# Optimization experiments

Measured on AMD Instinct MI355X. Metric: run time of the kernel, lower is better.

## Reference

```python
import jax, jax.numpy as jnp
from jax import lax
import numpy as np

D_MODEL = 4096
BATCH = 1
SEQ = 16384
DEPTH = 4

A_HEADS = 4
A_V_DIM = D_MODEL // 8
A_QK_DIM = A_V_DIM // 2
A_QK = A_HEADS * A_QK_DIM
A_WIDTH = A_HEADS * A_V_DIM
A_CHUNK = 64
CONV_WIDTH = 4
B_HEAD_DIM = 128
B_HEADS = 8
B_WIDTH = B_HEADS * B_HEAD_DIM
Q_BLOCK = 128
POOL_WINDOWS = (2, 4, 8, 16)
C_GROUPS = 4
C_WIDTH = D_MODEL
C_GROUP_DIM = C_WIDTH // C_GROUPS

EVEN_SPLITS = (2 * A_QK, A_WIDTH, A_WIDTH, A_WIDTH, A_HEADS, A_HEADS,
               B_WIDTH, B_WIDTH, B_WIDTH, B_WIDTH)
EVEN_IN = sum(EVEN_SPLITS)
EVEN_MIX = A_WIDTH + B_WIDTH
ODD_IN = 2 * C_WIDTH

DEEPNORM_ALPHA = (2 * DEPTH) ** 0.25
DEEPNORM_BETA = (8 * DEPTH) ** -0.25
LN_EPS = 1e-5


def layer_norm(x, g, b):
    xf = x.astype(jnp.float32)
    mu = xf.mean(-1, keepdims=True)
    var = jnp.square(xf - mu).mean(-1, keepdims=True)
    return ((xf - mu) * lax.rsqrt(var + LN_EPS) * g + b).astype(x.dtype)


def head_norm(h, w):
    mu = h.mean(-1, keepdims=True)
    var = jnp.square(h - mu).mean(-1, keepdims=True)
    return (h - mu) * lax.rsqrt(var + LN_EPS) * w


def causal_dwconv(x, w):
    K = w.shape[0]
    S = x.shape[1]
    xp = jnp.pad(x, ((0, 0), (K - 1, 0), (0, 0)))
    return sum(w[j] * xp[:, j:j + S] for j in range(K))


def mlstm_chunkwise(q, k, v, log_i, log_f):
    f32 = jnp.float32
    Bsz, S, H, dk = q.shape
    dv = v.shape[-1]
    L = A_CHUNK
    NC = S // L
    q = q.astype(f32) * dk ** -0.5

    def chunks(a):
        return a.astype(f32).reshape(Bsz, NC, L, H, -1).transpose(1, 0, 3, 2, 4)

    def gchunks(a):
        return a.astype(f32).reshape(Bsz, NC, L, H).transpose(1, 0, 3, 2)

    causal = jnp.tril(jnp.ones((L, L), dtype=bool))

    def step(carry, inp):
        C, n, m = carry
        qc, kc, vc, li, lf = inp
        b = jnp.cumsum(lf, axis=-1)
        dmat = jnp.where(causal, b[..., :, None] - b[..., None, :] + li[..., None, :], -jnp.inf)
        inter = b + m[..., None]
        m_t = jnp.maximum(inter, dmat.max(-1))
        w_intra = jnp.exp(dmat - m_t[..., None])
        s_intra = jnp.einsum('bhtd,bhsd->bhts', qc, kc) * w_intra
        w_inter = jnp.exp(inter - m_t)
        num = (jnp.einsum('bhts,bhsv->bhtv', s_intra, vc)
               + w_inter[..., None] * jnp.einsum('bhtd,bhdv->bhtv', qc, C))
        den = s_intra.sum(-1) + w_inter * jnp.einsum('bhtd,bhd->bht', qc, n)
        den = jnp.maximum(jnp.abs(den), jnp.exp(-m_t))
        h = num / den[..., None]
        b_last = b[..., -1]
        wdec = b_last[..., None] - b + li
        m_new = jnp.maximum(b_last + m, wdec.max(-1))
        ws = jnp.exp(wdec - m_new[..., None])
        carry_decay = jnp.exp(b_last + m - m_new)
        C_new = carry_decay[..., None, None] * C + jnp.einsum('bhs,bhsd,bhsv->bhdv', ws, kc, vc)
        n_new = carry_decay[..., None] * n + jnp.einsum('bhs,bhsd->bhd', ws, kc)
        return (C_new, n_new, m_new), h

    init = (jnp.zeros((Bsz, H, dk, dv), f32), jnp.zeros((Bsz, H, dk), f32),
            jnp.zeros((Bsz, H), f32))
    _, h = lax.scan(step, init, (chunks(q), chunks(k), chunks(v), gchunks(log_i), gchunks(log_f)))
    return h.transpose(1, 0, 3, 2, 4).reshape(Bsz, S, H, dv)


def stick_breaking(q, k, v):
    f32 = jnp.float32
    Bsz, S, H, dh = q.shape
    NQB = S // Q_BLOCK
    qt = (q.astype(f32) * dh ** -0.5).transpose(0, 2, 1, 3)
    kt = k.astype(f32).transpose(0, 2, 1, 3)
    vt = v.astype(f32).transpose(0, 2, 1, 3)
    ar = jnp.arange(Q_BLOCK)
    diag_mask = ar[None, :] < ar[:, None]
    outs = []
    for i in range(NQB):
        start, end = i * Q_BLOCK, (i + 1) * Q_BLOCK
        mask = jnp.concatenate([jnp.ones((Q_BLOCK, start), dtype=bool), diag_mask], axis=1)
        z = jnp.einsum('bhqd,bhsd->bhqs', qt[:, :, start:end], kt[:, :, :end])
        ls = jax.nn.log_sigmoid(z)
        log_keep = jnp.where(mask, ls - z, 0.0)
        between = lax.cumsum(log_keep, axis=3, reverse=True) - log_keep
        weights = jnp.where(mask, jnp.exp(ls + between), 0.0)
        outs.append(jnp.einsum('bhqs,bhsd->bhqd', weights, vt[:, :, :end]))
    out = jnp.concatenate(outs, axis=2)
    return out.transpose(0, 2, 1, 3).reshape(Bsz, S, H * dh)


def even_mixer(u, w_in, conv_w, igate_b, fgate_b, head_norm_w, w_out):
    f32 = jnp.float32
    Bsz, S, _ = u.shape
    p = u @ w_in
    idx = np.cumsum(EVEN_SPLITS)[:-1].tolist()
    qkA, vA, oA, zA, iA, fA, qB, kB, vB, zB = jnp.split(p, idx, axis=-1)
    qkA = jax.nn.silu(causal_dwconv(qkA, conv_w))
    qA, kA = jnp.split(qkA, 2, axis=-1)
    log_i = iA.astype(f32) + igate_b
    log_f = jax.nn.log_sigmoid(fA.astype(f32) + fgate_b)
    hA = mlstm_chunkwise(qA.reshape(Bsz, S, A_HEADS, A_QK_DIM),
                         kA.reshape(Bsz, S, A_HEADS, A_QK_DIM),
                         vA.reshape(Bsz, S, A_HEADS, A_V_DIM), log_i, log_f)
    hA = jax.nn.sigmoid(oA.astype(f32)).reshape(Bsz, S, A_HEADS, A_V_DIM) * hA
    hA = head_norm(hA, head_norm_w.reshape(A_HEADS, A_V_DIM)).reshape(Bsz, S, A_WIDTH)
    hA = hA * jax.nn.silu(zA.astype(f32))
    hB = stick_breaking(qB.reshape(Bsz, S, B_HEADS, B_HEAD_DIM),
                        kB.reshape(Bsz, S, B_HEADS, B_HEAD_DIM),
                        vB.reshape(Bsz, S, B_HEADS, B_HEAD_DIM))
    hB = hB * jax.nn.silu(zB.astype(f32))
    mix = jnp.concatenate([hA, hB], axis=-1).astype(u.dtype)
    return mix @ w_out


def pool_mixer(u, w_in, pool_w, pool_b, pool_scale, w_out):
    f32 = jnp.float32
    Bsz, S, _ = u.shape
    p = u @ w_in
    v, z = jnp.split(p, 2, axis=-1)
    vg = v.astype(f32).reshape(Bsz, S, C_GROUPS, C_GROUP_DIM)
    csum = jnp.concatenate([jnp.zeros_like(vg[:, :1]), jnp.cumsum(vg, axis=1)], axis=1)
    pos = jnp.arange(1, S + 1, dtype=f32)
    groups = []
    for g, w in enumerate(POOL_WINDOWS):
        cg = csum[:, :, g]
        lag = jnp.concatenate([jnp.zeros_like(cg[:, :w - 1]), cg[:, :S + 1 - w]], axis=1)
        mean = (cg[:, 1:] - lag) / jnp.minimum(pos, w)[None, :, None]
        groups.append(mean - vg[:, :, g])
    pooled = jnp.stack(groups, axis=2)
    mixed = jnp.einsum('bsgc,gcd->bsgd', pooled, pool_w.astype(f32)) + pool_b
    h = mixed.reshape(Bsz, S, C_WIDTH) * pool_scale * jax.nn.silu(z.astype(f32))
    return h.astype(u.dtype) @ w_out


def _even_params(ks, l):
    D = D_MODEL
    return {
        'ada_w_%d' % l: jax.random.normal(next(ks), (D, 3 * D)) * (0.2 * D ** -0.5),
        'ada_b_%d' % l: jax.random.normal(next(ks), (3 * D,)) * 0.01,
        'w_in_%d' % l: jax.random.normal(next(ks), (D, EVEN_IN)) * D ** -0.5,
        'conv_w_%d' % l: jax.random.normal(next(ks), (CONV_WIDTH, 2 * A_QK)) * CONV_WIDTH ** -0.5,
        'igate_b_%d' % l: jax.random.normal(next(ks), (A_HEADS,)) * 0.1,
        'fgate_b_%d' % l: 3.0 + jnp.linspace(0.0, 3.0, A_HEADS) + jax.random.normal(next(ks), (A_HEADS,)) * 0.1,
        'head_norm_w_%d' % l: 1.0 + jax.random.normal(next(ks), (A_WIDTH,)) * 0.02,
        'w_out_%d' % l: jax.random.normal(next(ks), (EVEN_MIX, D)) * (EVEN_MIX ** -0.5 * DEEPNORM_BETA),
        'ln_g_%d' % l: 1.0 + jax.random.normal(next(ks), (D,)) * 0.02,
        'ln_b_%d' % l: jax.random.normal(next(ks), (D,)) * 0.02,
    }


def _odd_params(ks, l):
    D = D_MODEL
    return {
        'ada_w_%d' % l: jax.random.normal(next(ks), (D, 3 * D)) * (0.2 * D ** -0.5),
        'ada_b_%d' % l: jax.random.normal(next(ks), (3 * D,)) * 0.01,
        'w_in_%d' % l: jax.random.normal(next(ks), (D, ODD_IN)) * D ** -0.5,
        'pool_w_%d' % l: jax.random.normal(next(ks), (C_GROUPS, C_GROUP_DIM, C_GROUP_DIM)) * C_GROUP_DIM ** -0.5,
        'pool_b_%d' % l: jax.random.normal(next(ks), (C_GROUPS, C_GROUP_DIM)) * 0.02,
        'pool_scale_%d' % l: 1.0 + jax.random.normal(next(ks), (C_WIDTH,)) * 0.1,
        'w_out_%d' % l: jax.random.normal(next(ks), (C_WIDTH, D)) * (C_WIDTH ** -0.5 * DEEPNORM_BETA),
        'ln_g_%d' % l: 1.0 + jax.random.normal(next(ks), (D,)) * 0.02,
        'ln_b_%d' % l: jax.random.normal(next(ks), (D,)) * 0.02,
    }


def setup_inputs(seed: int = 0) -> dict:
    key = jax.random.key(seed)
    ks = iter(jax.random.split(key, 64))
    params = {
        'x': jax.random.normal(next(ks), (BATCH, SEQ, D_MODEL), dtype=jnp.float32),
        'c': jax.random.normal(next(ks), (BATCH, D_MODEL), dtype=jnp.float32),
    }
    for l in range(DEPTH):
        params.update(_even_params(ks, l) if l % 2 == 0 else _odd_params(ks, l))
    return params


def reference(x, c,
              ada_w_0, ada_b_0, w_in_0, conv_w_0, igate_b_0, fgate_b_0, head_norm_w_0, w_out_0, ln_g_0, ln_b_0,
              ada_w_1, ada_b_1, w_in_1, pool_w_1, pool_b_1, pool_scale_1, w_out_1, ln_g_1, ln_b_1,
              ada_w_2, ada_b_2, w_in_2, conv_w_2, igate_b_2, fgate_b_2, head_norm_w_2, w_out_2, ln_g_2, ln_b_2,
              ada_w_3, ada_b_3, w_in_3, pool_w_3, pool_b_3, pool_scale_3, w_out_3, ln_g_3, ln_b_3):
    ada = [(ada_w_0, ada_b_0), (ada_w_1, ada_b_1), (ada_w_2, ada_b_2), (ada_w_3, ada_b_3)]
    post = [(ln_g_0, ln_b_0), (ln_g_1, ln_b_1), (ln_g_2, ln_b_2), (ln_g_3, ln_b_3)]
    mixers = [
        (w_in_0, conv_w_0, igate_b_0, fgate_b_0, head_norm_w_0, w_out_0),
        (w_in_1, pool_w_1, pool_b_1, pool_scale_1, w_out_1),
        (w_in_2, conv_w_2, igate_b_2, fgate_b_2, head_norm_w_2, w_out_2),
        (w_in_3, pool_w_3, pool_b_3, pool_scale_3, w_out_3),
    ]
    c_act = jax.nn.silu(c)
    for l in range(DEPTH):
        mod = c_act @ ada[l][0] + ada[l][1]
        shift, scale, gate = jnp.split(mod, 3, axis=-1)
        u = x * (1.0 + scale[:, None, :]) + shift[:, None, :]
        if l % 2 == 0:
            y = even_mixer(u, *mixers[l])
        else:
            y = pool_mixer(u, *mixers[l])
        x = layer_norm(DEEPNORM_ALPHA * x + (1.0 + gate[:, None, :]) * y, *post[l])
    return x
```

## Files before the change

### kernel.hip

```cpp
#include <hip/hip_runtime.h>
#include <cstdio>
#include <cstdint>

#ifndef REP_P0
#define REP_P0 1
#endif
#ifndef REP_E2
#define REP_E2 1
#endif
#ifndef REP_E3
#define REP_E3 1
#endif
#ifndef REP_ROWS
#define REP_ROWS 1
#endif
#ifndef REP_GEMM
#define REP_GEMM 1
#endif
#ifndef MK_MULTI
#define MK_MULTI 0
#endif

namespace pg8 {
#define PG8_LAS __attribute__((address_space(3)))
// ... 566 lines not shown
        vreg[i] = *(const u32x4*)(P + (size_t)(64 * c + s) * EVEN_N + (p < 64 ? 2048 + h * 512 + p * 8 : 10240 + h * 256 + (p - 64) * 8)); }
    __syncthreads();
    if (wave == 0) {
        const int m = 64 * c + lane;
        const float lf = logsigmoidf_acc(GATES[(size_t)m * 8 + 4 + h] + fgb[h]), li = GATES[(size_t)m * 8 + h] + igb[h];
        const float b = wave_incl_sum(lf, lane), g = li - b, pm = wave_incl_max(g, lane), gmax = __shfl(pm, 63), blast = __shfl(b, 63);
        const float mprev = sMP[h * 256 + c];
        const float mt = fmaxf(b + mprev, b + pm);
        const float mnew = fmaxf(blast + mprev, blast + gmax);
        sb[lane] = b; sli[lane] = li; smt[lane] = mt; sws[lane] = expf(blast + g - mnew);
        sb[256 + lane] = expf(b + mprev - mt);
        EMT[(size_t)m * 4 + h] = expf(-mt);
        if (lane == 0) CDEC[c * 4 + h] = expf(blast + mprev - mnew);
    }
    __syncthreads();
    {
        const int d2 = tid & 127, tq = tid >> 7;
        const int dk = 2 * d2, r5 = dk & 31, pos = (dk & ~31) + 8 * ((r5 >> 2) & 3) + 4 * (r5 >> 4) + (r5 & 3);
        unsigned xw[2][19]; float cw0[2][4], cw1[2][4];
#pragma unroll
        for (int part = 0; part < 2; ++part) { const int col = part * 1024 + h * 256 + 2 * d2;
#pragma unroll
            for (int j = 0; j < 19; ++j) { const int mr = 64 * c + 16 * tq - 3 + j; xw[part][j] = (mr >= 0) ? *(const unsigned*)(P + (size_t)(mr >= 0 ? mr : 0) * EVEN_N + col) : 0u; }
#pragma unroll
            for (int j = 0; j < 4; ++j) { cw0[part][j] = conv_w[j * 2048 + col]; cw1[part][j] = conv_w[j * 2048 + col + 1]; } }
#pragma unroll
        for (int part = 0; part < 2; ++part) {
            unsigned kw0[8], kw1[8]; float p0 = 0.f, p1 = 0.f;
#pragma unroll
            for (int tt = 0; tt < 16; ++tt) {
                const int t = 16 * tq + tt, mr = 64 * c + t;
                float y0 = 0.f, y1 = 0.f;
#pragma unroll
                for (int j = 0; j < 4; ++j) { const unsigned w = xw[part][tt + j]; y0 += cw0[part][j] * bflo(w); y1 += cw1[part][j] * bfhi(w); }
                y0 = y0 * pg8::sigmoidf_fast(y0); y1 = y1 * pg8::sigmoidf_fast(y1);
                if (part == 0) { const float wq = sb[256 + t] * 0.0625f; *(LAS unsigned*)(sq + t * 528 + d2 * 4) = pk2(y0 * 0.0625f, y1 * 0.0625f); *(unsigned*)(QC + (size_t)mr * 1024 + h * 256 + pos) = pk2(y0 * wq, y1 * wq); }
                else { const float wsv = sws[t]; *(LAS unsigned*)(sk + t * 528 + d2 * 4) = pk2(y0, y1);
                    const float s0 = y0 * wsv, s1 = y1 * wsv;
                    if (tt & 1) { kw0[tt >> 1] = pk2(p0, s0); kw1[tt >> 1] = pk2(p1, s1); } else { p0 = s0; p1 = s1; } }
            }
            if (part == 1) { bf16* kr = KCT + (size_t)item * 16384 + (size_t)dk * 64 + 16 * tq;
                *(u32x4*)(kr) = (u32x4){kw0[0], kw0[1], kw0[2], kw0[3]}; *(u32x4*)(kr + 8) = (u32x4){kw0[4], kw0[5], kw0[6], kw0[7]};
                *(u32x4*)(kr + 64) = (u32x4){kw1[0], kw1[1], kw1[2], kw1[3]}; *(u32x4*)(kr + 72) = (u32x4){kw1[4], kw1[5], kw1[6], kw1[7]}; }
        }
    }
    __syncthreads();
    {
        const int wv = __builtin_amdgcn_readfirstlane(tid >> 6), ta = wv & 3, wh = wv >> 2, fr = lane & 15, fq = lane >> 4;
        f32x4 z0 = (f32x4){0.f, 0.f, 0.f, 0.f}, z1 = z0;
#pragma unroll
        for (int kk = 0; kk < 8; ++kk) { const bf16x8 af = *(const LAS bf16x8*)(sq + (16 * ta + fr) * 528 + (32 * kk + 8 * fq) * 2);
            const bf16x8 b0 = *(const LAS bf16x8*)(sk + (32 * wh + fr) * 528 + (32 * kk + 8 * fq) * 2), b1 = *(const LAS bf16x8*)(sk + (32 * wh + 16 + fr) * 528 + (32 * kk + 8 * fq) * 2);
            z0 = __builtin_amdgcn_mfma_f32_16x16x32_bf16(af, b0, z0, 0, 0, 0); z1 = __builtin_amdgcn_mfma_f32_16x16x32_bf16(af, b1, z1, 0, 0, 0); }
        const int s0 = 32 * wh + fr, s1 = s0 + 16; const float e0 = sli[s0] - sb[s0], e1 = sli[s1] - sb[s1];
#pragma unroll
        for (int r = 0; r < 4; ++r) { const int t = 16 * ta + 4 * fq + r; const float bm = sb[t] - smt[t];
            const float w0 = (s0 <= t) ? expf(bm + e0) : 0.f, w1 = (s1 <= t) ? expf(bm + e1) : 0.f;
            *(LAS unsigned short*)(sS + (t * 64 + s0) * 2) = (unsigned short)f2bf(z0[r] * w0); *(LAS unsigned short*)(sS + (t * 64 + s1) * 2) = (unsigned short)f2bf(z1[r] * w1); }
    }
    __syncthreads();
    *(u32x4*)(SB + (size_t)item * 4096 + tid * 8) = *(const LAS u32x4*)(sS + tid * 16);
#pragma unroll
    for (int i = 0; i < 12; ++i) { const int idx = tid + NTHR * i, s = idx / 96, p = idx % 96; LAS unsigned char* d = sVc + s * E2_VC_PITCH + p * 16;
        *(LAS u32x2*)d = (u32x2){vreg[i].x, vreg[i].y}; *(LAS u32x2*)(d + 8) = (u32x2){vreg[i].z, vreg[i].w}; }
    __syncthreads();
    {
        const int cp = lane >> 3, pc = lane & 7;
#pragma unroll
        for (int rd = 0; rd < 6; ++rd) {
            const int R = wave * 6 + rd, v0 = 16 * R + 2 * cp;
            unsigned x[8];
#pragma unroll
            for (int j = 0; j < 8; ++j) x[j] = *(const LAS unsigned*)(sVc + (8 * pc + j) * E2_VC_PITCH + v0 * 2);
            const u32x4 lo = (u32x4){__builtin_amdgcn_perm(x[1], x[0], 0x05040100u), __builtin_amdgcn_perm(x[3], x[2], 0x05040100u), __builtin_amdgcn_perm(x[5], x[4], 0x05040100u), __builtin_amdgcn_perm(x[7], x[6], 0x05040100u)};
            const u32x4 hi = (u32x4){__builtin_amdgcn_perm(x[1], x[0], 0x07060302u), __builtin_amdgcn_perm(x[3], x[2], 0x07060302u), __builtin_amdgcn_perm(x[5], x[4], 0x07060302u), __builtin_amdgcn_perm(x[7], x[6], 0x07060302u)};
            bf16* dst;
            if (R < 32) dst = VT + (size_t)item * 32768 + (size_t)v0 * 64 + 8 * pc;
            else { const int vb = v0 - 512; dst = VBT + ((size_t)(c * 8 + 2 * h + (vb >> 7)) * 128 + (vb & 127)) * 64 + 8 * pc; }
            *(u32x4*)dst = lo; *(u32x4*)(dst + 64) = hi;
        }
    }
}

constexpr int AT_Q = 0, AT_K = AT_Q + 64 * 272, AT_VT = AT_K + 64 * 272, AT_Z = AT_VT + 128 * 144, AT_W = AT_Z + 64 * 272, AT_MIN = AT_W + 64 * 144, AT_O = 0;
static_assert(AT_MIN + 64 <= RING_BYTES && 64 * 528 <= AT_VT, "attention LDS map");
#define AT_BAR() do { asm volatile("s_waitcnt lgkmcnt(0)" ::: "memory"); __builtin_amdgcn_s_barrier(); asm volatile("" ::: "memory"); } while (0)
__device__ __forceinline__ void e3_attn_item(int hb, int qt, const bf16* P, const bf16* QB2, const bf16* KB2, const bf16* VBT, bf16* MIX, LAS unsigned char* lds) {
    int tid = threadIdx.x; asm volatile("" : "+v"(tid));
    const int lane = tid & 63, wave = __builtin_amdgcn_readfirstlane(tid >> 6), fr = lane & 15, fq = lane >> 4;
    LAS unsigned char* sQ = lds + AT_Q; LAS unsigned char* sK = lds + AT_K; LAS unsigned char* sVT = lds + AT_VT; LAS unsigned char* sW = lds + AT_W;
    LAS float* sZ = (LAS float*)(lds + AT_Z); LAS float* sMin = (LAS float*)(lds + AT_MIN); LAS float* sO = (LAS float*)(lds + AT_O);
    const int q0 = qt * 64, t = tid >> 3, sg = tid & 7;
    const int ta = wave & 3, wh = wave >> 2;
    u32x4 rk[2], rv[2];
#pragma unroll
    for (int i = 0; i < 2; ++i) { const int idx = tid + NTHR * i; rk[i] = *(const u32x4*)(P + (size_t)(64 * qt + (idx >> 4)) * EVEN_N + 9216 + hb * 128 + (idx & 15) * 8); rv[i] = *(const u32x4*)(VBT + (size_t)(qt * 8 + hb) * 8192 + idx * 8); }
    __syncthreads();
#pragma unroll
    for (int i = 0; i < 2; ++i) { const int idx = tid + NTHR * i, row = idx >> 4, p = idx & 15;
        *(LAS u32x4*)(sQ + row * 272 + p * 16) = *(const u32x4*)(P + (size_t)(64 * qt + row) * EVEN_N + 8192 + hb * 128 + p * 8); }
    float R = 0.f; f32x4 acc[4];
#pragma unroll
    for (int e = 0; e < 4; ++e) acc[e] = (f32x4){0.f, 0.f, 0.f, 0.f};
    for (int kb = qt; kb >= 0; --kb) {
        const int k0 = kb * 64;
        AT_BAR();
#pragma unroll
        for (int i = 0; i < 2; ++i) { const int idx = tid + NTHR * i;
            *(LAS u32x4*)(sK + (idx >> 4) * 272 + (idx & 15) * 16) = rk[i];
            *(LAS u32x4*)(sVT + (idx >> 3) * 144 + (idx & 7) * 16) = rv[i]; }
        { const int kn = kb > 0 ? kb - 1 : 0;
#pragma unroll
            for (int i = 0; i < 2; ++i) { const int idx = tid + NTHR * i; rk[i] = *(const u32x4*)(P + (size_t)(64 * kn + (idx >> 4)) * EVEN_N + 9216 + hb * 128 + (idx & 15) * 8); rv[i] = *(const u32x4*)(VBT + (size_t)(kn * 8 + hb) * 8192 + idx * 8); } }
        AT_BAR();
        {
            f32x4 z0 = (f32x4){0.f, 0.f, 0.f, 0.f}, z1 = z0;
#pragma unroll
            for (int kk = 0; kk < 4; ++kk) { const bf16x8 af = *(const LAS bf16x8*)(sQ + (16 * ta + fr) * 272 + (32 * kk + 8 * fq) * 2);
                const bf16x8 b0 = *(const LAS bf16x8*)(sK + (32 * wh + fr) * 272 + (32 * kk + 8 * fq) * 2), b1 = *(const LAS bf16x8*)(sK + (32 * wh + 16 + fr) * 272 + (32 * kk + 8 * fq) * 2);
                z0 = __builtin_amdgcn_mfma_f32_16x16x32_bf16(af, b0, z0, 0, 0, 0); z1 = __builtin_amdgcn_mfma_f32_16x16x32_bf16(af, b1, z1, 0, 0, 0); }
#pragma unroll
            for (int r = 0; r < 4; ++r) { sZ[(16 * ta + 4 * fq + r) * 68 + 32 * wh + fr] = z0[r]; sZ[(16 * ta + 4 * fq + r) * 68 + 32 * wh + 16 + fr] = z1[r]; }
        }
        AT_BAR();
        {
            const f32x4 za = *(const LAS f32x4*)(sZ + t * 68 + 8 * sg), zb = *(const LAS f32x4*)(sZ + t * 68 + 8 * sg + 4);
            const float z[8] = {za.x, za.y, za.z, za.w, zb.x, zb.y, zb.z, zb.w};
            float sp[8], tot = 0.f;
#pragma unroll
            for (int i = 0; i < 8; ++i) { const bool ok = (k0 + 8 * sg + i) < (q0 + t); sp[i] = ok ? softplusf_fast(z[i]) : 0.f; tot += sp[i]; }
            float v = tot;
#pragma unroll
            for (int o = 1; o < 8; o <<= 1) { const float u = __shfl_down(v, o, 8); if (sg + o < 8) v += u; }
            const float rowtot = __shfl(v, 0, 8);
            float suf = R + (v - tot);
            float w[8];
#pragma unroll
            for (int i = 7; i >= 0; --i) { const bool ok = (k0 + 8 * sg + i) < (q0 + t); w[i] = ok ? __expf(z[i] - sp[i] - suf) : 0.f; suf += sp[i]; }
            *(LAS u32x4*)(sW + t * 144 + sg * 16) = (u32x4){pk2(w[0], w[1]), pk2(w[2], w[3]), pk2(w[4], w[5]), pk2(w[6], w[7])};
            R += rowtot;
            const float mn = wave_min(R);
            if (lane == 0) sMin[wave] = mn;
        }
        AT_BAR();
        {
#pragma unroll
            for (int kk = 0; kk < 2; ++kk) { const bf16x8 af = *(const LAS bf16x8*)(sW + (16 * ta + fr) * 144 + (32 * kk + 8 * fq) * 2);
#pragma unroll
                for (int e = 0; e < 4; ++e) { const bf16x8 bfr = *(const LAS bf16x8*)(sVT + (16 * (4 * wh + e) + fr) * 144 + (32 * kk + 8 * fq) * 2);
                    acc[e] = __builtin_amdgcn_mfma_f32_16x16x32_bf16(af, bfr, acc[e], 0, 0, 0); } }
        }
        float mn = sMin[0];
#pragma unroll
        for (int w = 1; w < 8; ++w) mn = fminf(mn, sMin[w]);
        if (mn > SB_EXIT) break;
    }
    __syncthreads();
#pragma unroll
    for (int e = 0; e < 4; ++e)
#pragma unroll
        for (int r = 0; r < 4; ++r) sO[(16 * ta + 4 * fq + r) * 132 + 16 * (4 * wh + e) + fr] = acc[e][r];
    __syncthreads();
    {
        const size_t m = (size_t)(q0 + t);
#pragma unroll
        for (int half = 0; half < 2; ++half) { const int d0 = 64 * half + 8 * sg;
            const f32x4 oa = *(const LAS f32x4*)(sO + t * 132 + d0), ob = *(const LAS f32x4*)(sO + t * 132 + d0 + 4);
            float zf[8]; unpack8(*(const u32x4*)(P + m * EVEN_N + 11264 + hb * 128 + d0), zf);
            u32x4 o; o.x = pk2(oa.x * zf[0], oa.y * zf[1]); o.y = pk2(oa.z * zf[2], oa.w * zf[3]); o.z = pk2(ob.x * zf[4], ob.y * zf[5]); o.w = pk2(ob.z * zf[6], ob.w * zf[7]);
            *(u32x4*)(MIX + m * EVEN_MIX + 2048 + hb * 128 + d0) = o; }
    }
}

#define SC_BAR() do { asm volatile("s_waitcnt lgkmcnt(0)" ::: "memory"); __builtin_amdgcn_s_barrier(); asm volatile("" ::: "memory"); } while (0)
constexpr int SC_SLICES = 8, SC_ITEMS = 4 * (SC_SLICES + 1) * 2;
constexpr int SC_SQ = 0, SC_SS = 16384, SC_SWI = 24576, SC_SVT = 25088, SC_SKT = 33280, SC_SET = 49664;
constexpr int SC_NSET = 3, SC_PUB = 32;
static_assert(SC_NSET * SC_SET <= RING_BYTES, "scan LDS map");
__device__ __forceinline__ void e3_scan_item(int h, int sl, int half, const bf16* QC, const bf16* KCT, const bf16* SB, const bf16* VT, const float* WINTER, const float* CDEC,
                                             float* NUM, float* DENR, const bf16* ONES, unsigned* prog, LAS unsigned char* lds) {
    int tid = threadIdx.x; asm volatile("" : "+v"(tid));
    const int lane = tid & 63, wave = __builtin_amdgcn_readfirstlane(tid >> 6), fr = lane & 15, fq = lane >> 4;
    const bool ones = (sl == SC_SLICES);
    __syncthreads();
    if (wave & 2) {
        const int wl = (wave & 1) | ((wave >> 2) << 1), rr = lane >> 2, q = (lane & 3) ^ ((rr & 8) ? 2 : 0);
        const unsigned offQ = (unsigned)(rr * 1024 + q * 8) * 2u, off64 = (unsigned)(rr * 64 + q * 8) * 2u;
        const char* gQ = (const char*)(QC + (size_t)(16 * wl) * 1024 + h * 256 + 128 * half) + offQ;
        const char* gK = (const char*)(KCT + (size_t)h * 16384 + (size_t)(128 * half + 32 * wl) * 64) + off64;
        const char* gS = (const char*)(SB + (size_t)h * 4096 + (size_t)(16 * (2 * half + (wl >> 1))) * 64) + off64 + (wl & 1) * 64;
        const int vrow = 32 * (wl >> 1) + 8 * (rr >> 2) + 4 * (wl & 1) + (rr & 3);
        const char* gV = (ones ? (const char*)ONES + (size_t)(16 * wl) * 128 + off64 : (const char*)(VT + (size_t)h * 32768 + (size_t)(64 * sl) * 64) + (size_t)vrow * 128 + (size_t)(q * 16));
        const float* gC = CDEC + h;
#define SC_DMA16(src, dstoff) __builtin_amdgcn_global_load_lds((const unsigned*)(src), (LAS unsigned*)(lds + (dstoff)), 16, 0, 0)
#define SC_DMA4(src, dstoff) __builtin_amdgcn_global_load_lds((const unsigned*)(src), (LAS unsigned*)(lds + (dstoff)), 4, 0, 0)
#define SC_DMA(cc, setoff) do { const int _c = (cc) < 255 ? (cc) : 255; const int _so = (setoff); \
            _Pragma("unroll") for (int kt = 0; kt < 4; ++kt) SC_DMA16(gQ + (size_t)_c * 131072 + kt * 64, _so + SC_SQ + (wl * 4 + kt) * 1024); \
            _Pragma("unroll") for (int j = 0; j < 4; ++j) SC_DMA16(gK + (size_t)_c * 131072 + (j >> 1) * 2048 + (j & 1) * 64, _so + SC_SKT + ((2 * wl + (j >> 1)) * 2 + (j & 1)) * 1024); \
            SC_DMA16(gS + (size_t)_c * 32768, _so + SC_SS + wl * 1024); \
            _Pragma("unroll") for (int k2 = 0; k2 < 2; ++k2) SC_DMA16(gV + (ones ? (size_t)0 : (size_t)_c * 262144) + k2 * 64, _so + SC_SVT + (wl * 2 + k2) * 1024); \
            SC_DMA4(gC + _c * 4, _so + SC_SWI + 256); } while (0)
        SC_DMA(0, 0); SC_DMA(1, SC_SET);
        asm volatile("s_waitcnt vmcnt(12)" ::: "memory");
        int so2 = 2 * SC_SET;
        for (int c = 0; c < 256; ++c) {
            SC_BAR();
            SC_DMA(c + 2, so2);
            asm volatile("s_waitcnt vmcnt(12)" ::: "memory");
            so2 = (so2 == 2 * SC_SET) ? 0 : so2 + SC_SET;
        }
        asm volatile("s_waitcnt vmcnt(0)" ::: "memory");
        SC_BAR();
#undef SC_DMA16
#undef SC_DMA4
#undef SC_DMA
    } else if (wave < 2) {
        f32x4 C[2][8];
#pragma unroll
        for (int u = 0; u < 2; ++u)
#pragma unroll
            for (int i = 0; i < 8; ++i) C[u][i] = (f32x4){0.f, 0.f, 0.f, 0.f};
        const int lo = fr * 64 + ((fq ^ ((fr >> 3) << 1)) * 16);
        int sco = 0;
        bf16* NUMh = (bf16*)NUM + (size_t)half * ((size_t)M * 2048); float* DENRh = DENR + (size_t)half * ((size_t)M * 4);
        __builtin_amdgcn_s_setprio(2);
        for (int c = 0; c < 256; ++c) {
            if (c > 0 && (c & (SC_PUB - 1)) == 0) asm volatile("s_waitcnt vmcnt(0)" ::: "memory");
            SC_BAR();
            const LAS unsigned char* sb_ = lds + sco; sco = (sco == 2 * SC_SET) ? 0 : sco + SC_SET;
            const LAS unsigned char* qbase = sb_ + SC_SQ + lo; const LAS unsigned char* sbase = sb_ + SC_SS + lo; const LAS unsigned char* kbase = sb_ + SC_SKT + lo;
            const LAS float* sWI = (const LAS float*)(sb_ + SC_SWI);
#define SC_LD4(F, base, s1) do { _Pragma("unroll") for (int _j = 0; _j < 4; ++_j) F[_j] = *(const LAS bf16x8*)((base) + _j * (s1)); } while (0)
#define SC_SB __builtin_amdgcn_sched_barrier(0)
#define SC_USE4(F) asm volatile("" :: "v"(F[0]), "v"(F[1]), "v"(F[2]), "v"(F[3]))
#define SC_CVT(dst, t) do { _Pragma("unroll") for (int _u = 0; _u < 2; ++_u) { \
                const u32x4 _w = (u32x4){pk2n(C[_u][t][0], C[_u][t][1]), pk2n(C[_u][t][2], C[_u][t][3]), pk2n(C[_u][(t) + 1][0], C[_u][(t) + 1][1]), pk2n(C[_u][(t) + 1][2], C[_u][(t) + 1][3])}; dst[_u] = __builtin_bit_cast(bf16x8, _w); } } while (0)
#define SC_INTER(cbv, F) do { _Pragma("unroll") for (int _u = 0; _u < 2; ++_u) _Pragma("unroll") for (int _a = 0; _a < 4; ++_a) o[_u][_a] = __builtin_amdgcn_mfma_f32_16x16x32_bf16(cbv[_u], F[_a], o[_u][_a], 0, 0, 0); } while (0)
#define SC_SCALE(t) do { _Pragma("unroll") for (int _u = 0; _u < 2; ++_u) { C[_u][t] = C[_u][t] * cdec; C[_u][(t) + 1] = C[_u][(t) + 1] * cdec; asm volatile("" : "+v"(C[_u][t]), "+v"(C[_u][(t) + 1])); } } while (0)
#define SC_MIX(nv) do { _Pragma("unroll") for (int _g = 0; _g < 8; ++_g) { __builtin_amdgcn_sched_group_barrier(0x008, 1, 0); __builtin_amdgcn_sched_group_barrier(0x002, nv, 0); } } while (0)
#define SC_UPD(F, b, k) do { _Pragma("unroll") for (int _i = 0; _i < 4; ++_i) _Pragma("unroll") for (int _u = 0; _u < 2; ++_u) \
                C[_u][4 * (b) + _i] = __builtin_amdgcn_mfma_f32_16x16x32_bf16(F[_i], v[_u][k], C[_u][4 * (b) + _i], 0, 0, 0); } while (0)
            {
                bf16x8 v[2][2], F0[4], F1[4], cba[2], cbb[2]; f32x4 o[2][4];
                const float cdec = sWI[64];
#pragma unroll
                for (int u = 0; u < 2; ++u)
#pragma unroll
                    for (int a = 0; a < 4; ++a) o[u][a] = (f32x4){0.f, 0.f, 0.f, 0.f};
                SC_LD4(F0, qbase, 4096);
                SC_CVT(cba, 0);
                SC_SB;
                SC_USE4(F0); SC_SB; SC_LD4(F1, qbase + 1024, 4096);
#pragma unroll
// ... 154 lines not shown
            for (int j = 0; j < 4; ++j) {
                float cur[8], zf[8]; unpack8(rc[j], cur); unpack8(rz[j], zf);
#pragma unroll
                for (int e = 0; e < 8; ++e) sum[e] += cur[e];
                const int tt = t + j; const float inv = 1.0f / (float)((tt + 1) < w ? (tt + 1) : w);
                float o[8];
#pragma unroll
                for (int e = 0; e < 8; ++e) o[e] = ((sum[e] * inv - cur[e]) + pb[e]) * ps[e] * zf[e];
                *(u32x4*)(H + (size_t)tt * D + cg * 8) = (u32x4){pk2(o[0], o[1]), pk2(o[2], o[3]), pk2(o[4], o[5]), pk2(o[6], o[7])};
                if (tt - w + 1 >= 0) { float old[8]; unpack8(ro[j], old);
#pragma unroll
                    for (int e = 0; e < 8; ++e) sum[e] -= old[e]; }
            }
        }
    }
}

constexpr int N_PHASES = 24;
__global__ void __launch_bounds__(NTHR, 2) fwd_kernel(Args a) {
    extern __shared__ __attribute__((aligned(16))) unsigned char lds_raw[];
    LAS unsigned char* lds = (LAS unsigned char*)lds_raw;
    const int tid = threadIdx.x, G = gridDim.x;
    unsigned char* ws = a.ws;
    for (int u = tid; u < (LDS_BYTES - LDSCTL_OFF) / 4; u += NTHR) ((LAS unsigned*)(lds + LDSCTL_OFF))[u] = 0u;
    __syncthreads();
    unsigned* barw = (unsigned*)(ws + WS_CTL) + CW_BAR;
    XcdBarrier bar; bar.bar = barw; bar.x = 0; bar.st = nullptr;
    if (!MK_MULTI) bar = xcd_barrier_post(barw, (volatile LAS unsigned*)(lds + MISC_OFF) + 8);
    const int lo = a.ph_lo, hi = a.ph_hi;
#define IN(k) (lo <= (k) && (k) < hi)
#define SEAM(k) do { if (!MK_MULTI && IN(k) && IN((k) + 1)) xcd_barrier_next(bar); } while (0)
#define SEAM0(k) do { if (!MK_MULTI && IN(k) && IN((k) + 1)) xcd_barrier(bar); } while (0)

    float* MOD = (float*)(ws + WS_MOD); float* GATES = (float*)(ws + WS_GATES);
    bf16* U = (bf16*)(ws + WS_U); float* T = (float*)(ws + WS_T); bf16* YB = (bf16*)(ws + WS_T); bf16* XH = (bf16*)(ws + WS_T + 128 * MiB);     bf16* P = (bf16*)(ws + WS_P); bf16* MIX = (bf16*)(ws + WS_MIX);
    float* NUM = (float*)(ws + WS_NUM2); bf16* POOLED = (bf16*)(ws + WS_NUM);
    float* WINTER = (float*)(ws + WS_WINTER); float* EMT = (float*)(ws + WS_EMT); float* CDEC = (float*)(ws + WS_CDEC); float* DENR = (float*)(ws + WS_DENR); float* BLWM = (float*)(ws + WS_CDEC + 65536);
    bf16* SB = (bf16*)(ws + WS_S); bf16* QC = (bf16*)(ws + WS_QC); bf16* KC = (bf16*)(ws + WS_KC); bf16* VT = (bf16*)(ws + WS_VT); bf16* VBT = (bf16*)(ws + WS_VBT); bf16* QB2 = (bf16*)(ws + WS_T); bf16* KB2 = (bf16*)(ws + WS_T + 32 * MiB);

    float* BIAS = (float*)(ws + WS_BIAS);
    if (IN(0)) { phase_mods(a, lds, G); } SEAM0(0);
    if (IN(1)) { for (int rep = 0; rep < REP_P0; ++rep) phase_weights(a, lds, G); } SEAM(1);
    if (IN(2)) {
#pragma unroll 1
        for (int lp = 0; lp < 2; ++lp) {
            const bf16* wbp = (const bf16*)(ws + WS_W + (size_t)lp * W_PAIR);
            const bf16* Wt_pool_ = (const bf16*)((const unsigned char*)wbp + W_IN_E + W_OUT_E + W_IN_O); bf16* Wt_in_o_ = (bf16*)((unsigned char*)wbp + W_IN_E + W_OUT_E);
            pg8::Gemm g{Wt_pool_, (const bf16*)(ws + WS_P) + (size_t)lp * D * D, D, D, 1024, 1024, D, 0, 4}; pg8::StaticOrder S; S.init(D, D, G, (int)blockIdx.x);
            pg8::EpiColScale E{Wt_in_o_, D, MOD + (2 * lp + 1) * 12288 + D}; pg8::gemm_phase<pg8::EpiColScale, pg8::StaticOrder, true>(lds, g, S, E);
        }
    }
    if (IN(3)) { phase_rows<true, false, false>(a.in[I_X], nullptr, nullptr, nullptr, nullptr, U, nullptr, (const bf16*)(ws + WS_WG), (const float*)(ws + WS_WG + 262144), GATES, lds, G); } SEAM(3);

#pragma unroll 1
    for (int lp = 0; lp < 2; ++lp) {
        const int pb = 4 + 10 * lp;
        const bf16* wb = (const bf16*)(ws + WS_W + (size_t)lp * W_PAIR);
        const bf16* Wt_in_e = wb; const bf16* Wt_out_e = (const bf16*)((const unsigned char*)wb + W_IN_E); const bf16* Wt_in_o = (const bf16*)((const unsigned char*)wb + W_IN_E + W_OUT_E);
        const bf16* Wt_pool = (const bf16*)((const unsigned char*)wb + W_IN_E + W_OUT_E + W_IN_O); const bf16* Wt_out_o = (const bf16*)((const unsigned char*)wb + W_IN_E + W_OUT_E + W_IN_O + W_POOL);
        const float* conv_w = lp ? a.in[24] : a.in[5]; const float* igb = lp ? a.in[25] : a.in[6]; const float* fgb = lp ? a.in[26] : a.in[7]; const float* hnw = lp ? a.in[27] : a.in[8];
        const float* lng_e = lp ? a.in[29] : a.in[10]; const float* lnb_e = lp ? a.in[30] : a.in[11];
        const float* pool_b = lp ? a.in[35] : a.in[16]; const float* pool_s = lp ? a.in[36] : a.in[17];
        const float* lng_o = lp ? a.in[38] : a.in[19]; const float* lnb_o = lp ? a.in[39] : a.in[20];
        const float* xcur_e = lp ? (const float*)a.out : a.in[I_X];
        const float* mod_e = MOD + (2 * lp) * 12288; const float* mod_o = MOD + (2 * lp + 1) * 12288;

        if (IN(pb + 0)) { chunk_gate_sums(GATES, igb, fgb, BLWM, G);
            pg8::Gemm g{U, Wt_in_e, M, EVEN_N, D, D, D, 0, 0}; pg8::StaticOrder S; S.init(M, EVEN_N, G, (int)blockIdx.x);
            pg8::EpiAct E{P, EVEN_N, 0, BIAS + (2 * lp) * 12288}; pg8::gemm_phase<pg8::EpiAct, pg8::StaticOrder, true>(lds, g, S, E); }
        SEAM(pb + 0);
        if (IN(pb + 1)) for (int rep = 0; rep < REP_E2; ++rep) {
            e2_preamble(BLWM, lds);
            for (int it = blockIdx.x; it < 1024; it += G) e2_prep_item(it >> 2, it & 3, P, conv_w, GATES, igb, fgb, QC, KC, SB, VT, VBT, QB2, KB2, WINTER, EMT, CDEC, lds);
        }
        SEAM(pb + 1);
        const bool fusedE4 = G > 2 * SC_ITEMS;
        unsigned* PROG = (unsigned*)(ws + WS_CTL + 32768) + lp * 128;
        if (IN(pb + 2)) for (int rep = 0; rep < REP_E3; ++rep) {
            const int nscan = G > 2 * SC_ITEMS ? SC_ITEMS : 0;
#define SC_CALL(it) e3_scan_item(((it) >> 1) / (SC_SLICES + 1), ((it) >> 1) % (SC_SLICES + 1), (it) & 1, QC, KC, SB, VT, WINTER, CDEC, NUM, DENR, (const bf16*)(ws + WS_CDEC + 131072), PROG + (it), lds)
            if ((int)blockIdx.x < nscan) { const int g_ = (int)blockIdx.x & 7, s_ = (int)blockIdx.x >> 3; SC_CALL(((g_ >> 1) * (SC_SLICES + 1) + s_) * 2 + (g_ & 1)); }
            else {
                if (nscan == 0) for (int it = blockIdx.x; it < SC_ITEMS; it += G) SC_CALL(it);
                for (int it = blockIdx.x - nscan; it < 2048; it += G - nscan) { const int r = 2047 - it; e3_attn_item(r & 7, r >> 3, P, QB2, KB2, VBT, MIX, lds); }
                if (nscan) e4_fused((int)blockIdx.x - nscan, G - nscan, PROG, NUM, DENR, EMT, P, hnw, MIX, lds);
            }
#undef SC_CALL
        }
        if (!fusedE4 || MK_MULTI) SEAM(pb + 2);
        if (IN(pb + 3) && !fusedE4) { phase_e4(NUM, DENR, EMT, P, hnw, MIX, G); }
        SEAM(pb + 3);
        if (IN(pb + 4)) { pg8::Gemm g{MIX, Wt_out_e, M, D, EVEN_MIX, EVEN_MIX, EVEN_MIX, 0, 0}; pg8::StaticOrder S; S.init(M, D, G, (int)blockIdx.x);
            pg8::EpiAct E{YB, D, 2, nullptr}; pg8::gemm_phase<pg8::EpiAct, pg8::StaticOrder, true>(lds, g, S, E); }
        SEAM(pb + 4);
        if (IN(pb + 5)) for (int rep = 0; rep < REP_ROWS; ++rep) {
            if (lp == 0) phase_rows<false, false, false>(a.in[I_X], YB, mod_e + 2 * D, lng_e, lnb_e, U, XH, nullptr, nullptr, nullptr, lds, G);
            else phase_rows<false, true, false>(XH, YB, mod_e + 2 * D, lng_e, lnb_e, U, XH, nullptr, nullptr, nullptr, lds, G);
        }
        SEAM(pb + 5);
        if (IN(pb + 6)) { pg8::Gemm g{U, Wt_in_o, M, ODD_IN, D, D, D, 0, 0}; pg8::StaticOrder S; S.init(M, ODD_IN, G, (int)blockIdx.x);
            pg8::EpiAct E{P, ODD_IN, 1, BIAS + (2 * lp + 1) * 12288}; pg8::gemm_phase<pg8::EpiAct, pg8::StaticOrder, true>(lds, g, S, E); }
        SEAM(pb + 6);
        if (IN(pb + 7)) { phase_o2(P, pool_b, pool_s, MIX, G); }
        SEAM(pb + 7);
        if (IN(pb + 8)) for (int rep = 0; rep < REP_GEMM; ++rep) { pg8::Gemm g{MIX, Wt_out_o, M, D, D, D, D, 0, 0}; pg8::StaticOrder S; S.init(M, D, G, (int)blockIdx.x);
            pg8::EpiAct E{YB, D, 2, nullptr}; pg8::gemm_phase<pg8::EpiAct, pg8::StaticOrder, true>(lds, g, S, E); }
        SEAM(pb + 8);
        if (IN(pb + 9)) {
            if (lp == 0) phase_rows<false, true, false>(XH, YB, mod_o + 2 * D, lng_o, lnb_o, U, XH, (const bf16*)(ws + WS_WG) + 8 * D, (const float*)(ws + WS_WG + 262144) + 8, GATES, lds, G);
            else phase_rows<false, true, true>(XH, YB, mod_o + 2 * D, lng_o, lnb_o, a.out, nullptr, nullptr, nullptr, nullptr, lds, G);
        }
        SEAM(pb + 9);
    }
#undef IN
#undef SEAM
}

extern "C" void kernel_launch(void* const* d_in, const int* in_sizes, int n_in, void* d_out, int out_size, void* d_ws, size_t ws_size, hipStream_t stream) {
    static int grid = 0;
    if (grid == 0) {
        if (n_in != 40 || in_sizes[0] != M * D || out_size != M * D || ws_size < WS_END) { fprintf(stderr, "kernel_launch: unexpected shapes (n_in %d, in0 %d, out %d, ws %zu < %zu)\n", n_in, n_in > 0 ? in_sizes[0] : -1, out_size, ws_size, (size_t)WS_END); grid = -1; return; }
        int dev = 0, cus = 0, per_cu = 0;
        if (hipGetDevice(&dev) != hipSuccess || hipDeviceGetAttribute(&cus, hipDeviceAttributeMultiprocessorCount, dev) != hipSuccess) { grid = -1; return; }
        if (hipFuncSetAttribute((const void*)fwd_kernel, hipFuncAttributeMaxDynamicSharedMemorySize, LDS_BYTES) != hipSuccess) { fprintf(stderr, "kernel_launch: hipFuncSetAttribute failed\n"); grid = -1; return; }
        if (hipOccupancyMaxActiveBlocksPerMultiprocessor(&per_cu, (const void*)fwd_kernel, NTHR, LDS_BYTES) != hipSuccess || per_cu < 1)
            fprintf(stderr, "kernel_launch: note: occupancy query reports %d workgroups per CU\n", per_cu);
        (void)hipGetLastError();
        grid = cus;
    }
    if (grid < 0) return;
    if (hipMemsetAsync((char*)d_ws + WS_CTL, 0, CTL_ZERO_BYTES, stream) != hipSuccess) return;
    Args a{};
    for (int i = 0; i < 40; ++i) a.in[i] = (const float*)d_in[i];
    a.out = (float*)d_out; a.ws = (unsigned char*)d_ws;
#if MK_MULTI
    for (int p = 0; p < N_PHASES; ++p) { a.ph_lo = p; a.ph_hi = p + 1; hipLaunchKernelGGL(fwd_kernel, dim3(grid), dim3(NTHR), LDS_BYTES, stream, a); }
#else
    a.ph_lo = 0; a.ph_hi = N_PHASES; hipLaunchKernelGGL(fwd_kernel, dim3(grid), dim3(NTHR), LDS_BYTES, stream, a);
#endif
}
```

Before: 7.746 ms.

## Process 128-query tiles per attention work item to reuse K/V loads

The stick-breaking attention item now covers 128 query rows instead of 64, so each wave owns one 16-row query tile and computes all 64 key columns and all 128 output dims. Each K/V block loaded into LDS is shared by twice as many queries, and the number of work items halves. The intent is to halve the global K/V traffic and the per-item barrier and loop overhead. In exchange it doubles the accumulator registers per wave, gives fewer items for load balancing, and the early-exit test now waits on the slower of two rows per thread.

```diff
diff --git a/kernel.hip b/kernel.hip
--- a/kernel.hip
+++ b/kernel.hip
@@ -672,27 +672,27 @@
     }
 }
 
-constexpr int AT_Q = 0, AT_K = AT_Q + 64 * 272, AT_VT = AT_K + 64 * 272, AT_Z = AT_VT + 128 * 144, AT_W = AT_Z + 64 * 272, AT_MIN = AT_W + 64 * 144, AT_O = 0;
-static_assert(AT_MIN + 64 <= RING_BYTES && 64 * 528 <= AT_VT, "attention LDS map");
+constexpr int AT_Q = 0, AT_K = AT_Q + 128 * 272, AT_VT = AT_K + 64 * 272, AT_Z = AT_VT + 128 * 144, AT_W = AT_Z + 128 * 272, AT_MIN = AT_W + 128 * 144, AT_O = 0;
+static_assert(AT_MIN + 64 <= RING_BYTES && 128 * 528 <= AT_Z, "attention LDS map");
 #define AT_BAR() do { asm volatile("s_waitcnt lgkmcnt(0)" ::: "memory"); __builtin_amdgcn_s_barrier(); asm volatile("" ::: "memory"); } while (0)
-__device__ __forceinline__ void e3_attn_item(int hb, int qt, const bf16* P, const bf16* QB2, const bf16* KB2, const bf16* VBT, bf16* MIX, LAS unsigned char* lds) {
+__device__ __forceinline__ void e3_attn_item(int hb, int qp, const bf16* P, const bf16* QB2, const bf16* KB2, const bf16* VBT, bf16* MIX, LAS unsigned char* lds) {
     int tid = threadIdx.x; asm volatile("" : "+v"(tid));
     const int lane = tid & 63, wave = __builtin_amdgcn_readfirstlane(tid >> 6), fr = lane & 15, fq = lane >> 4;
     LAS unsigned char* sQ = lds + AT_Q; LAS unsigned char* sK = lds + AT_K; LAS unsigned char* sVT = lds + AT_VT; LAS unsigned char* sW = lds + AT_W;
     LAS float* sZ = (LAS float*)(lds + AT_Z); LAS float* sMin = (LAS float*)(lds + AT_MIN); LAS float* sO = (LAS float*)(lds + AT_O);
-    const int q0 = qt * 64, t = tid >> 3, sg = tid & 7;
-    const int ta = wave & 3, wh = wave >> 2;
+    const int q0 = qp * 128, t = tid >> 3, sg = tid & 7, kb0 = 2 * qp + 1;
+    const int ta = wave;
     u32x4 rk[2], rv[2];
 #pragma unroll
-    for (int i = 0; i < 2; ++i) { const int idx = tid + NTHR * i; rk[i] = *(const u32x4*)(P + (size_t)(64 * qt + (idx >> 4)) * EVEN_N + 9216 + hb * 128 + (idx & 15) * 8); rv[i] = *(const u32x4*)(VBT + (size_t)(qt * 8 + hb) * 8192 + idx * 8); }
-    __syncthreads();
-#pragma unroll
-    for (int i = 0; i < 2; ++i) { const int idx = tid + NTHR * i, row = idx >> 4, p = idx & 15;
-        *(LAS u32x4*)(sQ + row * 272 + p * 16) = *(const u32x4*)(P + (size_t)(64 * qt + row) * EVEN_N + 8192 + hb * 128 + p * 8); }
-    float R = 0.f; f32x4 acc[4];
-#pragma unroll
-    for (int e = 0; e < 4; ++e) acc[e] = (f32x4){0.f, 0.f, 0.f, 0.f};
-    for (int kb = qt; kb >= 0; --kb) {
+    for (int i = 0; i < 2; ++i) { const int idx = tid + NTHR * i; rk[i] = *(const u32x4*)(P + (size_t)(64 * kb0 + (idx >> 4)) * EVEN_N + 9216 + hb * 128 + (idx & 15) * 8); rv[i] = *(const u32x4*)(VBT + (size_t)(kb0 * 8 + hb) * 8192 + idx * 8); }
+    __syncthreads();
+#pragma unroll
+    for (int i = 0; i < 4; ++i) { const int idx = tid + NTHR * i, row = idx >> 4, p = idx & 15;
+        *(LAS u32x4*)(sQ + row * 272 + p * 16) = *(const u32x4*)(P + (size_t)(q0 + row) * EVEN_N + 8192 + hb * 128 + p * 8); }
+    float R[2] = {0.f, 0.f}; f32x4 acc[8];
+#pragma unroll
+    for (int e = 0; e < 8; ++e) acc[e] = (f32x4){0.f, 0.f, 0.f, 0.f};
+    for (int kb = kb0; kb >= 0; --kb) {
         const int k0 = kb * 64;
         AT_BAR();
 #pragma unroll
@@ -704,32 +704,40 @@
             for (int i = 0; i < 2; ++i) { const int idx = tid + NTHR * i; rk[i] = *(const u32x4*)(P + (size_t)(64 * kn + (idx >> 4)) * EVEN_N + 9216 + hb * 128 + (idx & 15) * 8); rv[i] = *(const u32x4*)(VBT + (size_t)(kn * 8 + hb) * 8192 + idx * 8); } }
         AT_BAR();
         {
-            f32x4 z0 = (f32x4){0.f, 0.f, 0.f, 0.f}, z1 = z0;
+            f32x4 z[4];
+#pragma unroll
+            for (int kt = 0; kt < 4; ++kt) z[kt] = (f32x4){0.f, 0.f, 0.f, 0.f};
 #pragma unroll
             for (int kk = 0; kk < 4; ++kk) { const bf16x8 af = *(const LAS bf16x8*)(sQ + (16 * ta + fr) * 272 + (32 * kk + 8 * fq) * 2);
-                const bf16x8 b0 = *(const LAS bf16x8*)(sK + (32 * wh + fr) * 272 + (32 * kk + 8 * fq) * 2), b1 = *(const LAS bf16x8*)(sK + (32 * wh + 16 + fr) * 272 + (32 * kk + 8 * fq) * 2);
-                z0 = __builtin_amdgcn_mfma_f32_16x16x32_bf16(af, b0, z0, 0, 0, 0); z1 = __builtin_amdgcn_mfma_f32_16x16x32_bf16(af, b1, z1, 0, 0, 0); }
-#pragma unroll
-            for (int r = 0; r < 4; ++r) { sZ[(16 * ta + 4 * fq + r) * 68 + 32 * wh + fr] = z0[r]; sZ[(16 * ta + 4 * fq + r) * 68 + 32 * wh + 16 + fr] = z1[r]; }
+#pragma unroll
+                for (int kt = 0; kt < 4; ++kt) { const bf16x8 bq = *(const LAS bf16x8*)(sK + (16 * kt + fr) * 272 + (32 * kk + 8 * fq) * 2);
+                    z[kt] = __builtin_amdgcn_mfma_f32_16x16x32_bf16(af, bq, z[kt], 0, 0, 0); } }
+#pragma unroll
+            for (int kt = 0; kt < 4; ++kt)
+#pragma unroll
+                for (int r = 0; r < 4; ++r) sZ[(16 * ta + 4 * fq + r) * 68 + 16 * kt + fr] = z[kt][r];
         }
         AT_BAR();
         {
-            const f32x4 za = *(const LAS f32x4*)(sZ + t * 68 + 8 * sg), zb = *(const LAS f32x4*)(sZ + t * 68 + 8 * sg + 4);
-            const float z[8] = {za.x, za.y, za.z, za.w, zb.x, zb.y, zb.z, zb.w};
-            float sp[8], tot = 0.f;
-#pragma unroll
-            for (int i = 0; i < 8; ++i) { const bool ok = (k0 + 8 * sg + i) < (q0 + t); sp[i] = ok ? softplusf_fast(z[i]) : 0.f; tot += sp[i]; }
-            float v = tot;
-#pragma unroll
-            for (int o = 1; o < 8; o <<= 1) { const float u = __shfl_down(v, o, 8); if (sg + o < 8) v += u; }
-            const float rowtot = __shfl(v, 0, 8);
-            float suf = R + (v - tot);
-            float w[8];
-#pragma unroll
-            for (int i = 7; i >= 0; --i) { const bool ok = (k0 + 8 * sg + i) < (q0 + t); w[i] = ok ? __expf(z[i] - sp[i] - suf) : 0.f; suf += sp[i]; }
-            *(LAS u32x4*)(sW + t * 144 + sg * 16) = (u32x4){pk2(w[0], w[1]), pk2(w[2], w[3]), pk2(w[4], w[5]), pk2(w[6], w[7])};
-            R += rowtot;
-            const float mn = wave_min(R);
+            float rmin = 3.0e38f;
+#pragma unroll
+            for (int hr = 0; hr < 2; ++hr) { const int row = t + 64 * hr;
+                const f32x4 za = *(const LAS f32x4*)(sZ + row * 68 + 8 * sg), zb = *(const LAS f32x4*)(sZ + row * 68 + 8 * sg + 4);
+                const float z[8] = {za.x, za.y, za.z, za.w, zb.x, zb.y, zb.z, zb.w};
+                float sp[8], tot = 0.f;
+#pragma unroll
+                for (int i = 0; i < 8; ++i) { const bool ok = (k0 + 8 * sg + i) < (q0 + row); sp[i] = ok ? softplusf_fast(z[i]) : 0.f; tot += sp[i]; }
+                float v = tot;
+#pragma unroll
+                for (int o = 1; o < 8; o <<= 1) { const float u = __shfl_down(v, o, 8); if (sg + o < 8) v += u; }
+                const float rowtot = __shfl(v, 0, 8);
+                float suf = R[hr] + (v - tot);
+                float w[8];
+#pragma unroll
+                for (int i = 7; i >= 0; --i) { const bool ok = (k0 + 8 * sg + i) < (q0 + row); w[i] = ok ? __expf(z[i] - sp[i] - suf) : 0.f; suf += sp[i]; }
+                *(LAS u32x4*)(sW + row * 144 + sg * 16) = (u32x4){pk2(w[0], w[1]), pk2(w[2], w[3]), pk2(w[4], w[5]), pk2(w[6], w[7])};
+                R[hr] += rowtot; rmin = fminf(rmin, R[hr]); }
+            const float mn = wave_min(rmin);
             if (lane == 0) sMin[wave] = mn;
         }
         AT_BAR();
@@ -737,7 +745,7 @@
 #pragma unroll
             for (int kk = 0; kk < 2; ++kk) { const bf16x8 af = *(const LAS bf16x8*)(sW + (16 * ta + fr) * 144 + (32 * kk + 8 * fq) * 2);
 #pragma unroll
-                for (int e = 0; e < 4; ++e) { const bf16x8 bfr = *(const LAS bf16x8*)(sVT + (16 * (4 * wh + e) + fr) * 144 + (32 * kk + 8 * fq) * 2);
+                for (int e = 0; e < 8; ++e) { const bf16x8 bfr = *(const LAS bf16x8*)(sVT + (16 * e + fr) * 144 + (32 * kk + 8 * fq) * 2);
                     acc[e] = __builtin_amdgcn_mfma_f32_16x16x32_bf16(af, bfr, acc[e], 0, 0, 0); } }
         }
         float mn = sMin[0];
@@ -747,18 +755,19 @@
     }
     __syncthreads();
 #pragma unroll
-    for (int e = 0; e < 4; ++e)
-#pragma unroll
-        for (int r = 0; r < 4; ++r) sO[(16 * ta + 4 * fq + r) * 132 + 16 * (4 * wh + e) + fr] = acc[e][r];
+    for (int e = 0; e < 8; ++e)
+#pragma unroll
+        for (int r = 0; r < 4; ++r) sO[(16 * ta + 4 * fq + r) * 132 + 16 * e + fr] = acc[e][r];
     __syncthreads();
     {
-        const size_t m = (size_t)(q0 + t);
-#pragma unroll
-        for (int half = 0; half < 2; ++half) { const int d0 = 64 * half + 8 * sg;
-            const f32x4 oa = *(const LAS f32x4*)(sO + t * 132 + d0), ob = *(const LAS f32x4*)(sO + t * 132 + d0 + 4);
-            float zf[8]; unpack8(*(const u32x4*)(P + m * EVEN_N + 11264 + hb * 128 + d0), zf);
-            u32x4 o; o.x = pk2(oa.x * zf[0], oa.y * zf[1]); o.y = pk2(oa.z * zf[2], oa.w * zf[3]); o.z = pk2(ob.x * zf[4], ob.y * zf[5]); o.w = pk2(ob.z * zf[6], ob.w * zf[7]);
-            *(u32x4*)(MIX + m * EVEN_MIX + 2048 + hb * 128 + d0) = o; }
+#pragma unroll
+        for (int hr = 0; hr < 2; ++hr) { const int row = t + 64 * hr; const size_t m = (size_t)(q0 + row);
+#pragma unroll
+            for (int half = 0; half < 2; ++half) { const int d0 = 64 * half + 8 * sg;
+                const f32x4 oa = *(const LAS f32x4*)(sO + row * 132 + d0), ob = *(const LAS f32x4*)(sO + row * 132 + d0 + 4);
+                float zf[8]; unpack8(*(const u32x4*)(P + m * EVEN_N + 11264 + hb * 128 + d0), zf);
+                u32x4 o; o.x = pk2(oa.x * zf[0], oa.y * zf[1]); o.y = pk2(oa.z * zf[2], oa.w * zf[3]); o.z = pk2(ob.x * zf[4], ob.y * zf[5]); o.w = pk2(ob.z * zf[6], ob.w * zf[7]);
+                *(u32x4*)(MIX + m * EVEN_MIX + 2048 + hb * 128 + d0) = o; } }
     }
 }
 
@@ -1079,7 +1088,7 @@
             if ((int)blockIdx.x < nscan) { const int g_ = (int)blockIdx.x & 7, s_ = (int)blockIdx.x >> 3; SC_CALL(((g_ >> 1) * (SC_SLICES + 1) + s_) * 2 + (g_ & 1)); }
             else {
                 if (nscan == 0) for (int it = blockIdx.x; it < SC_ITEMS; it += G) SC_CALL(it);
-                for (int it = blockIdx.x - nscan; it < 2048; it += G - nscan) { const int r = 2047 - it; e3_attn_item(r & 7, r >> 3, P, QB2, KB2, VBT, MIX, lds); }
+                for (int it = blockIdx.x - nscan; it < 1024; it += G - nscan) { const int r = 1023 - it; e3_attn_item(r & 7, r >> 3, P, QB2, KB2, VBT, MIX, lds); }
                 if (nscan) e4_fused((int)blockIdx.x - nscan, G - nscan, PROG, NUM, DENR, EMT, P, hnw, MIX, lds);
             }
 #undef SC_CALL
```

Measured after the change: 7.727 ms, median of 2. About the same (-0.2%).
